# Kernel optimization log

Hardware: AMD Instinct MI355X
Metric: run time of the kernel (lower is better)

The kernel has to match this reference:

```python
import math
import jax, jax.numpy as jnp
from jax import lax
import numpy as np

D_MODEL = 1024
BATCH = 16
SEQ = 2048
DEPTH = 4

PLE_DIM = 256
D_FF = 2816
RMS_EPS = 1e-6
N_BRANCH = 3
MIX_W = 512

HG_HEADS = 8
HG_DK = 64
HG_DV = 64
HG_CHUNK = 64
NSA_HEADS = 8
NSA_KV_HEADS = 2
NSA_HD = 64
CMP_LEN = 32
CMP_STRIDE = 16
CMP_HIDDEN = 128
SLC_BLOCK = 64
SLC_TOPN = 8
SLC_QBLOCK = 64
WIN = 256
WIN_QBLOCK = 128
RW_HEADS = 8
RW_HD = 64
RW_DECAY_LORA = 64
RW_A_LORA = 64
RW_GATE_LORA = 128
RW_GN_EPS = 64e-5
REL_BUCKETS = 32
REL_MAX_DIST = 128

HG_W = HG_HEADS * HG_DK
NSA_W = NSA_HEADS * NSA_HD
NSA_KV_W = NSA_KV_HEADS * NSA_HD
RW_W = RW_HEADS * RW_HD
RW_SIZES = (RW_W, RW_W, RW_W, RW_DECAY_LORA, RW_A_LORA, RW_GATE_LORA)
RW_COLS = 3 * RW_W + RW_DECAY_LORA + RW_A_LORA + RW_GATE_LORA
IN_SIZES = (HG_W, HG_W, HG_W, HG_W, NSA_W, NSA_KV_W, NSA_KV_W, NSA_KV_W, NSA_KV_W, NSA_KV_W, NSA_KV_W, 3 * NSA_HEADS, RW_COLS, N_BRANCH * D_MODEL)
IN_COLS = 4 * HG_W + NSA_W + 6 * NSA_KV_W + 3 * NSA_HEADS + RW_COLS + N_BRANCH * D_MODEL


def _split(t, sizes):
    return jnp.split(t, np.cumsum(sizes)[:-1].tolist(), axis=-1)


def rmsnorm(x, g, eps=RMS_EPS):
    xf = x.astype(jnp.float32)
    y = xf * lax.rsqrt(jnp.mean(xf * xf, axis=-1, keepdims=True) + eps)
    return (y * g.astype(jnp.float32)).astype(x.dtype)


def swiglu(x, w_gu, w_d):
    gate, up = jnp.split(x @ w_gu, 2, axis=-1)
    return (jax.nn.silu(gate) * up) @ w_d


def t5_bucket(n):
    n = jnp.maximum(n, 0)
    max_exact = REL_BUCKETS // 2
    nf = jnp.maximum(n, 1).astype(jnp.float32)
    large = max_exact + (jnp.log(nf / max_exact) / math.log(REL_MAX_DIST / max_exact) * (REL_BUCKETS - max_exact)).astype(jnp.int32)
    large = jnp.minimum(large, REL_BUCKETS - 1)
    return jnp.where(n < max_exact, n, large)


def masked_softmax(logits, mask):
    logits = jnp.where(mask, logits.astype(jnp.float32), -jnp.inf)
    m = jnp.max(logits, axis=-1, keepdims=True)
    m = jnp.where(jnp.isfinite(m), m, 0.0)
    e = jnp.exp(logits - m)
    return e / jnp.maximum(jnp.sum(e, axis=-1, keepdims=True), 1e-30)


def hgrn2(q_raw, f_raw, i_raw, g_raw, lb, norm_g):
    B, S, _ = q_raw.shape
    H, C = HG_HEADS, HG_CHUNK
    N = S // C
    f32 = jnp.float32
    z = f_raw.astype(f32)
    lb = jnp.maximum(lb, 0.0)
    log_f = jnp.logaddexp(jax.nn.log_sigmoid(z), jnp.log(lb) + jax.nn.log_sigmoid(-z))
    k = (1.0 - lb) * jax.nn.sigmoid(-z)
    q = jax.nn.silu(q_raw.astype(f32))
    v = i_raw.astype(f32)

    def chunks(t, d):
        return t.reshape(B, N, C, H, d).transpose(1, 0, 3, 2, 4)

    causal = jnp.tril(jnp.ones((C, C), dtype=bool))[:, :, None]

    def step(state, inp):
        qc, kc, vc, lfc = inp
        b = jnp.cumsum(lfc, axis=2)
        decay = jnp.exp(jnp.where(causal, b[:, :, :, None, :] - b[:, :, None, :, :], -jnp.inf))
        scores = jnp.sum(qc[:, :, :, None, :] * kc[:, :, None, :, :] * decay, axis=-1)
        o = scores @ vc + jnp.einsum("bhtd,bhde->bhte", qc * jnp.exp(b), state)
        b_end = b[:, :, -1:, :]
        state = jnp.exp(b_end[:, :, 0, :, None]) * state + jnp.einsum("bhsd,bhse->bhde", kc * jnp.exp(b_end - b), vc)
        return state, o

    state0 = jnp.zeros((B, H, HG_DK, HG_DV), f32)
    _, o = lax.scan(step, state0, (chunks(q, HG_DK), chunks(k, HG_DK), chunks(v, HG_DV), chunks(log_f, HG_DK)))
    o = o.transpose(1, 0, 3, 2, 4).reshape(B, S, H, HG_DV)
    o = o * lax.rsqrt(jnp.mean(o * o, axis=-1, keepdims=True) + RMS_EPS) * norm_g.astype(f32).reshape(H, HG_DV)
    o = o.reshape(B, S, H * HG_DV) * jax.nn.silu(g_raw.astype(f32))
    return o.astype(q_raw.dtype)


def nsa(q_raw, k_cmp, v_cmp, k_slc, v_slc, k_win, v_win, gate_raw, pe, w1, w2, rel_bias):
    B, S, _ = q_raw.shape
    G, HPG, Dh = NSA_KV_HEADS, NSA_HEADS // NSA_KV_HEADS, NSA_HD
    q = q_raw.reshape(B, S, G, HPG, Dh) * (Dh ** -0.5)
    kv = lambda t: t.reshape(B, S, G, Dh)
    pos = jnp.arange(S)

    n_cmp = (S - CMP_LEN) // CMP_STRIDE + 1
    blk_idx = np.arange(n_cmp)[:, None] * CMP_STRIDE + np.arange(CMP_LEN)[None, :]

    def compress(t, pe_, w1_, w2_):
        blocks = t[:, blk_idx] + pe_[None, None, :, None, :]
        hid = jax.nn.silu(jnp.einsum("bnlgd,ldh->bngh", blocks, w1_.reshape(CMP_LEN, Dh, CMP_HIDDEN)))
        return hid @ w2_

    kc = compress(kv(k_cmp), pe[0], w1[0], w2[0])
    vc = compress(kv(v_cmp), pe[1], w1[1], w2[1])
    dist_c = pos[:, None] - jnp.asarray(blk_idx[:, -1])[None, :]
    bias_c = rel_bias[t5_bucket(dist_c)].reshape(S, n_cmp, G, HPG).transpose(2, 3, 0, 1)
    p_cmp = masked_softmax(jnp.einsum("bsghd,bngd->bghsn", q, kc) + bias_c, dist_c >= 0)
    o_cmp = jnp.einsum("bghsn,bngd->bsghd", p_cmp, vc.astype(jnp.float32))

    n_slc = S // SLC_BLOCK
    s_lo = np.arange(n_slc) * SLC_BLOCK
    cover = ((blk_idx[:, :1] <= (s_lo + SLC_BLOCK - 1)[None, :]) & (blk_idx[:, -1:] >= s_lo[None, :])).astype(np.float32)
    imp = jnp.einsum("bghsn,nm->bgsm", p_cmp, jnp.asarray(cover))
    cur = (pos // SLC_BLOCK)[:, None]
    blk = jnp.arange(n_slc)[None, :]
    forced = (blk == 0) | (blk == cur) | (blk == cur - 1)
    score = jnp.where(forced, jnp.inf, jnp.where(blk <= cur, imp, -jnp.inf))
    n_sel = min(SLC_TOPN, n_slc)
    _, sel = lax.top_k(score, n_sel)

    ks = kv(k_slc).reshape(B, n_slc, SLC_BLOCK, G, Dh).transpose(0, 3, 1, 2, 4)
    vs = kv(v_slc).reshape(B, n_slc, SLC_BLOCK, G, Dh).transpose(0, 3, 1, 2, 4)
    n_qb = S // SLC_QBLOCK
    q_b = q.reshape(B, n_qb, SLC_QBLOCK, G, HPG, Dh).transpose(1, 0, 2, 3, 4, 5)
    sel_b = sel.reshape(B, G, n_qb, SLC_QBLOCK, n_sel).transpose(2, 0, 1, 3, 4)
    qpos_b = pos.reshape(n_qb, SLC_QBLOCK)
    bi = jnp.arange(B)[:, None, None, None]
    gi = jnp.arange(G)[None, :, None, None]
    table_g = rel_bias.reshape(REL_BUCKETS, G, HPG).transpose(1, 0, 2)
    n_keys = n_sel * SLC_BLOCK

    def slc_block(args):
        qb, sb, qp = args
        kg = ks[bi, gi, sb].reshape(B, G, SLC_QBLOCK, n_keys, Dh)
        vg = vs[bi, gi, sb].reshape(B, G, SLC_QBLOCK, n_keys, Dh)
        kpos = (sb[..., None] * SLC_BLOCK + jnp.arange(SLC_BLOCK)).reshape(B, G, SLC_QBLOCK, n_keys)
        dist = qp[None, None, :, None] - kpos
        bias = table_g[gi, t5_bucket(dist)].transpose(0, 1, 4, 2, 3)
        logits = jnp.einsum("bqghd,bgqkd->bghqk", qb, kg) + bias
        pr = masked_softmax(logits, (dist >= 0)[:, :, None])
        return jnp.einsum("bghqk,bgqkd->bqghd", pr, vg.astype(jnp.float32))

    o_slc = lax.map(slc_block, (q_b, sel_b, qpos_b)).transpose(1, 0, 2, 3, 4, 5).reshape(B, S, G, HPG, Dh)

    nwb = S // WIN_QBLOCK
    nprev = WIN // WIN_QBLOCK
    kw_len = (nprev + 1) * WIN_QBLOCK

    def band(t):
        tb = jnp.pad(t.reshape(B, nwb, WIN_QBLOCK, G, Dh), ((0, 0), (nprev, 0), (0, 0), (0, 0), (0, 0)))
        return jnp.concatenate([tb[:, j:j + nwb] for j in range(nprev + 1)], axis=2)

    kwb, vwb = band(kv(k_win)), band(kv(v_win))
    ka = np.arange(kw_len)
    rel = nprev * WIN_QBLOCK + np.arange(WIN_QBLOCK)[:, None] - ka[None, :]
    kpos_w = (np.arange(nwb)[:, None] - nprev) * WIN_QBLOCK + ka[None, :]
    mask_w = ((rel >= 0) & (rel < WIN))[None] & (kpos_w >= 0)[:, None, :]
    bias_w = rel_bias[t5_bucket(jnp.asarray(rel))].reshape(WIN_QBLOCK, kw_len, G, HPG).transpose(2, 3, 0, 1)
    qw = q.reshape(B, nwb, WIN_QBLOCK, G, HPG, Dh)
    pw = masked_softmax(jnp.einsum("bnqghd,bnkgd->bnghqk", qw, kwb) + bias_w, jnp.asarray(mask_w)[None, :, None, None])
    o_win = jnp.einsum("bnghqk,bnkgd->bnqghd", pw, vwb.astype(jnp.float32)).reshape(B, S, G, HPG, Dh)

    g = jax.nn.sigmoid(gate_raw.astype(jnp.float32)).reshape(B, S, G, HPG, 3)
    o = g[..., 0:1] * o_cmp + g[..., 1:2] * o_slc + g[..., 2:3] * o_win
    return o.reshape(B, S, NSA_W).astype(q_raw.dtype)


def rwkv7(proj, mu, w0, wB, a0, aB, gB, k_k, k_a, r_k, ln_w, ln_b):
    B, S, _ = proj.shape
    H, N = RW_HEADS, RW_HD
    f32 = jnp.float32
    prev = jnp.pad(proj, ((0, 0), (1, 0), (0, 0)))[:, :-1]
    xm = proj + (prev - proj) * mu
    r, k, v, wl, al, gl = _split(xm, RW_SIZES)
    w = -jax.nn.softplus(-(w0 + jnp.tanh(wl) @ wB)) - 0.5
    decay = jnp.exp(-jnp.exp(w.astype(f32)))
    a = jax.nn.sigmoid(a0 + al @ aB)
    g = jax.nn.sigmoid(gl) @ gB
    hd = lambda t: t.astype(f32).reshape(B, S, H, N)
    kk = hd(k * k_k)
    kk = kk / jnp.maximum(jnp.sqrt(jnp.sum(kk * kk, axis=-1, keepdims=True)), 1e-12)
    k = k * (1.0 + (a - 1.0) * k_a)
    r_h, k_h, v_h, a_h, w_h = hd(r), hd(k), hd(v), hd(a), hd(decay)
    tm = lambda t: t.transpose(1, 0, 2, 3)

    def step(st, inp):
        r_t, w_t, k_t, v_t, kk_t, a_t = inp
        sa = jnp.einsum("bhvk,bhk->bhv", st, -kk_t)
        st = st * w_t[:, :, None, :] + sa[..., None] * (kk_t * a_t)[:, :, None, :] + v_t[..., None] * k_t[:, :, None, :]
        return st, jnp.einsum("bhvk,bhk->bhv", st, r_t)

    st0 = jnp.zeros((B, H, N, N), f32)
    _, y = lax.scan(step, st0, (tm(r_h), tm(w_h), tm(k_h), tm(v_h), tm(kk), tm(a_h)))
    y = y.transpose(1, 0, 2, 3)
    mean = jnp.mean(y, axis=-1, keepdims=True)
    var = jnp.mean(jnp.square(y - mean), axis=-1, keepdims=True)
    y = (y - mean) * lax.rsqrt(var + RW_GN_EPS) * ln_w.astype(f32).reshape(H, N) + ln_b.astype(f32).reshape(H, N)
    y = y + jnp.sum(r_h * k_h * r_k.astype(f32), axis=-1, keepdims=True) * v_h
    return (y.reshape(B, S, H * N) * g.astype(f32)).astype(proj.dtype)


def setup_inputs(seed: int = 0) -> dict:
    key = jax.random.key(seed)
    keys = iter(jax.random.split(key, 40))
    f32 = jnp.float32
    L, D = DEPTH, D_MODEL

    def nrm(shape, scale):
        return jax.random.normal(next(keys), shape, f32) * scale

# ... rest of the reference not shown
```

## Files before the change

kernel.hip:

```cpp
#include <hip/hip_runtime.h>
#include <hip/hip_cooperative_groups.h>
#include <cstdio>
namespace cg = cooperative_groups;

#define LAS __attribute__((address_space(3)))
#define DI __device__ __forceinline__
typedef unsigned short bf16_t;
typedef short bf16x8 __attribute__((ext_vector_type(8)));
typedef float f32x4 __attribute__((ext_vector_type(4)));
typedef float f32x2 __attribute__((ext_vector_type(2)));
typedef float f32x16 __attribute__((ext_vector_type(16)));
typedef unsigned u32x4 __attribute__((ext_vector_type(4)));
typedef unsigned u32x2 __attribute__((ext_vector_type(2)));

constexpr int T_TOK = 32768, SEQ = 2048, NB = 16, DM = 1024, DFF = 2816, DEPTH = 4;
constexpr int PLD = 8448;
constexpr int C_HQ = 0, C_HF = 512, C_HI = 1024, C_HG = 1536, C_NQ = 2048, C_KC = 2560, C_VC = 2688, C_KS = 2816, C_VS = 2944,
              C_KW = 3072, C_VW = 3200, C_NG = 3328, C_RW = 3352, C_MG = 5376, IN_REAL = 5144, IN_COLS = 8216;
enum { I_X = 0, I_P, I_F1N, I_F1GU, I_F1D, I_MIXN, I_WIN, I_HGLB, I_HGN, I_PE, I_CW1, I_CW2, I_RELB, I_MU, I_W0, I_WB, I_A0, I_AB, I_GB,
       I_KK, I_KA, I_RK, I_LNW, I_LNB, I_WBR, I_WOUT, I_F2N, I_F2GU, I_F2D, I_PLEN, I_PLEG, I_PLEW, I_FINN, N_INPUTS };

constexpr size_t WS_BAR = 0;
constexpr size_t WS_PEB = 16384;
constexpr size_t WS_WBF = 20480;
// ... 397 lines not shown
    const bf16_t* base = (const bf16_t*)(p->ws + WS_PROJ) + (size_t)b * SEQ * PLD + C_RW + C;
    const bf16_t* ewa = (const bf16_t*)(p->ws + WS_UN) + (size_t)b * SEQ * 1024 + C;
    bf16_t* obase = (bf16_t*)(p->ws + WS_ORW) + (size_t)b * SEQ * 512 + C;
    const int kp = lane & 7, vr = lane >> 3, vrow = wv * 8 + vr;
    f32x2 S0 = {0.f, 0.f}, S1 = {0.f, 0.f}, S2 = {0.f, 0.f}, S3 = {0.f, 0.f};
    bf16_t pr[4], pk[4], pv[4], pe[4], pa[4], pg[4], qr, qk, qv;
#define RW_PREFETCH(T0) do { const int s0_ = (T0) + wv * 4; \
        _Pragma("unroll") for (int i = 0; i < 4; ++i) { const bf16_t* row = base + (size_t)(s0_ + i) * PLD; pr[i] = row[0]; pk[i] = row[512]; pv[i] = row[1024]; \
            pe[i] = ewa[(size_t)(s0_ + i) * 1024]; pa[i] = ewa[(size_t)(s0_ + i) * 1024 + 512]; pg[i] = obase[(size_t)(s0_ + i) * 512]; } \
        if (s0_ > 0) { const bf16_t* row = base + (size_t)(s0_ - 1) * PLD; qr = row[0]; qk = row[512]; qv = row[1024]; } else { qr = 0; qk = 0; qv = 0; } } while (0)
    RW_PREFETCH(0);
    __syncthreads();
    for (int blk = 0; blk < SEQ / 32; ++blk) {
        float* Bf = (float*)smem + (blk & 1) * BUF_F;
        float* Wd = Bf; float* NKK = Bf + 2048; float* AB = Bf + 4096; float* KX = Bf + 6144; float* WR = Bf + 8192; float* VS = Bf + 10240; float* SC = Bf + 12288; float* YS = Bf + 12352;
        float bon[4], gv[4];
        { float rp = bf2f(qr), kq = bf2f(qk), vp = bf2f(qv);
#pragma unroll
          for (int i = 0; i < 4; ++i) { const int t = wv * 4 + i;
              const float r1 = bf2f(pr[i]), k1 = bf2f(pk[i]), v1 = bf2f(pv[i]);
              const float r = r1 + (rp - r1) * mu_r, k = k1 + (kq - k1) * mu_k, v = v1 + (vp - v1) * mu_v; rp = r1; kq = k1; vp = v1;
              const float decay = __expf(-0.6065306597f * sigmoidf_(w0 + bf2f(pe[i]))), a = sigmoidf_(a0 + bf2f(pa[i])); gv[i] = bf2f(pg[i]);
              const float kkv = k * k_k; const float ssq = wave_sum(kkv * kkv); const float kkn = kkv / fmaxf(sqrtf(ssq), 1e-12f);
              const float kx = k * (1.0f + (a - 1.0f) * k_a), ab = kkn * a;
              const float br = wave_sum(ab * r), kr = wave_sum(kx * r); bon[i] = wave_sum(r * kx * r_k);
              Wd[t * 64 + c] = decay; NKK[t * 64 + c] = -kkn; AB[t * 64 + c] = ab; KX[t * 64 + c] = kx; WR[t * 64 + c] = decay * r; VS[t * 64 + c] = v;
              if (c == 0) { SC[t * 2] = br; SC[t * 2 + 1] = kr; } } }
        __syncthreads();
        if (blk + 1 < SEQ / 32) RW_PREFETCH((blk + 1) * 32);
#define RW_LOAD(T, w0v, w1v, n0, n1, b0, b1, x0, x1, q0, q1, vv, sc) do { const int o_ = (T) * 64 + kp * 8; \
            w0v = *(const f32x4*)(Wd + o_); w1v = *(const f32x4*)(Wd + o_ + 4); n0 = *(const f32x4*)(NKK + o_); n1 = *(const f32x4*)(NKK + o_ + 4); \
            b0 = *(const f32x4*)(AB + o_); b1 = *(const f32x4*)(AB + o_ + 4); x0 = *(const f32x4*)(KX + o_); x1 = *(const f32x4*)(KX + o_ + 4); \
            q0 = *(const f32x4*)(WR + o_); q1 = *(const f32x4*)(WR + o_ + 4); vv = VS[(T) * 64 + vrow]; sc = *(const f32x2*)(SC + (T) * 2); } while (0)
        f32x4 cw0, cw1, cn0, cn1, cb0, cb1, cx0, cx1, cq0, cq1; float cvv; f32x2 csc;
        RW_LOAD(0, cw0, cw1, cn0, cn1, cb0, cb1, cx0, cx1, cq0, cq1, cvv, csc);
#pragma nounroll
        for (int t8 = 0; t8 < 4; ++t8) {
            float ykeep = 0.f;
#pragma unroll
            for (int j = 0; j < 8; ++j) {
                const int t = t8 * 8 + j;
                const f32x4 w0v = cw0, w1v = cw1, n0 = cn0, n1 = cn1, b0 = cb0, b1 = cb1, x0 = cx0, x1 = cx1, q0 = cq0, q1 = cq1; const float vv = cvv; const f32x2 sc = csc;
                { const int tn = (t + 1) & 31; RW_LOAD(tn, cw0, cw1, cn0, cn1, cb0, cb1, cx0, cx1, cq0, cq1, cvv, csc); }
                const f32x2 sa2 = S0 * (f32x2){n0[0], n0[1]} + S1 * (f32x2){n0[2], n0[3]} + S2 * (f32x2){n1[0], n1[1]} + S3 * (f32x2){n1[2], n1[3]};
                const f32x2 y2 = S0 * (f32x2){q0[0], q0[1]} + S1 * (f32x2){q0[2], q0[3]} + S2 * (f32x2){q1[0], q1[1]} + S3 * (f32x2){q1[2], q1[3]};
                float sa = sa2[0] + sa2[1], yy = y2[0] + y2[1];
                sa += dpp_xor1(sa); yy += dpp_xor1(yy); sa += dpp_xor2(sa); yy += dpp_xor2(yy); sa += dpp_hmir(sa); yy += dpp_hmir(yy);
                const f32x2 sav = {sa, sa}, vv2 = {vv, vv};
                S0 = S0 * (f32x2){w0v[0], w0v[1]} + sav * (f32x2){b0[0], b0[1]} + vv2 * (f32x2){x0[0], x0[1]};
                S1 = S1 * (f32x2){w0v[2], w0v[3]} + sav * (f32x2){b0[2], b0[3]} + vv2 * (f32x2){x0[2], x0[3]};
                S2 = S2 * (f32x2){w1v[0], w1v[1]} + sav * (f32x2){b1[0], b1[1]} + vv2 * (f32x2){x1[0], x1[1]};
                S3 = S3 * (f32x2){w1v[2], w1v[3]} + sav * (f32x2){b1[2], b1[3]} + vv2 * (f32x2){x1[2], x1[3]};
                const float y = yy + sa * sc[0] + vv * sc[1];
                ykeep = (kp == j) ? y : ykeep;
            }
            YS[(t8 * 8 + kp) * 64 + vrow] = ykeep;
        }
#undef RW_LOAD
        __syncthreads();
#pragma unroll
        for (int i = 0; i < 4; ++i) { const int t = wv * 4 + i;
            const float y = YS[t * 64 + c]; const float mean = wave_sum(y) * (1.0f / 64.0f); const float dlt = y - mean;
            const float var = wave_sum(dlt * dlt) * (1.0f / 64.0f);
            float yn = dlt * rsqrtf(var + 64e-5f) * ln_w + ln_b; yn += bon[i] * VS[t * 64 + c];
            obase[(size_t)(blk * 32 + t) * 512] = f2bf(yn * gv[i]); }
    }
#undef RW_PREFETCH
    __syncthreads();
}

#define MFMA32(a, b, c) __builtin_amdgcn_mfma_f32_32x32x16_bf16((a), (b), (c), 0, 0, 0)
constexpr int KTS = 72;
DI bf16x8 pack8(float a0, float a1, float a2, float a3, float a4, float a5, float a6, float a7) {
    u32x4 w; w.x = pack2(a0, a1); w.y = pack2(a2, a3); w.z = pack2(a4, a5); w.w = pack2(a6, a7); return __builtin_bit_cast(bf16x8, w); }
DI bf16x8 ld_vfrag(const bf16_t* vt, int off) { const u32x2 lo = *(const u32x2*)(vt + off), hi = *(const u32x2*)(vt + off + 8); u32x4 w; w.x = lo.x; w.y = lo.y; w.z = hi.x; w.w = hi.y; return __builtin_bit_cast(bf16x8, w); }

struct FlashState { f32x16 o0, o1; float m, l; };

DI void flash_update(FlashState& st, f32x16& sc0, f32x16& sc1, const bf16_t* VT, int vs, int qi, int hl) {
    float mt = -INFINITY;
#pragma unroll
    for (int i = 0; i < 16; ++i) mt = fmaxf(mt, fmaxf(sc0[i], sc1[i]));
    mt = fmaxf(mt, shfl_xor_(mt, 32, qi + 32 * hl));
    const float mnew = fmaxf(st.m, mt), muse = (mnew == -INFINITY) ? 0.f : mnew;
    const float alpha = __builtin_amdgcn_exp2f(st.m - muse);
    float ls = 0.f;
#pragma unroll
    for (int i = 0; i < 16; ++i) { sc0[i] = __builtin_amdgcn_exp2f(sc0[i] - muse); sc1[i] = __builtin_amdgcn_exp2f(sc1[i] - muse); ls += sc0[i] + sc1[i]; }
    st.l = st.l * alpha + ls; st.m = mnew;
    st.o0 *= alpha; st.o1 *= alpha;
#pragma unroll
    for (int s = 0; s < 2; ++s) {
        const bf16x8 p0 = pack8(sc0[8 * s], sc0[8 * s + 1], sc0[8 * s + 2], sc0[8 * s + 3], sc0[8 * s + 4], sc0[8 * s + 5], sc0[8 * s + 6], sc0[8 * s + 7]);
        const bf16x8 p1 = pack8(sc1[8 * s], sc1[8 * s + 1], sc1[8 * s + 2], sc1[8 * s + 3], sc1[8 * s + 4], sc1[8 * s + 5], sc1[8 * s + 6], sc1[8 * s + 7]);
        st.o0 = MFMA32(ld_vfrag(VT, qi * vs + 16 * s + 4 * hl), p0, st.o0);
        st.o1 = MFMA32(ld_vfrag(VT, (32 + qi) * vs + 16 * s + 4 * hl), p0, st.o1);
        st.o0 = MFMA32(ld_vfrag(VT, qi * vs + 32 + 16 * s + 4 * hl), p1, st.o0);
        st.o1 = MFMA32(ld_vfrag(VT, (32 + qi) * vs + 32 + 16 * s + 4 * hl), p1, st.o1);
    }
}
DI void qk_tile(const bf16_t* KT, const bf16x8 (&qf)[4], int qi, int hl, f32x16& sc0, f32x16& sc1) {
#pragma unroll
    for (int i = 0; i < 16; ++i) { sc0[i] = 0.f; sc1[i] = 0.f; }
#pragma unroll
    for (int s = 0; s < 4; ++s) {
        const bf16x8 k0 = *(const bf16x8*)(KT + qi * KTS + 16 * s + 8 * hl), k1 = *(const bf16x8*)(KT + (32 + qi) * KTS + 16 * s + 8 * hl);
        sc0 = MFMA32(k0, qf[s], sc0); sc1 = MFMA32(k1, qf[s], sc1);
    }
}
struct KVRegs { u32x4 k, v; };
DI void kv_fetch(KVRegs& r, const bf16_t* pb, int kcol, int vcol, int k0) {
    const int tid = tid_();
    const unsigned ok_ = (unsigned)((k0 + (tid >> 3)) * PLD + kcol + (tid & 7) * 8) * 2u, ov_ = (unsigned)((k0 + (tid & 63)) * PLD + vcol + (tid >> 6) * 8) * 2u;
    r.k = *(const u32x4*)((const char*)pb + ok_);
    r.v = *(const u32x4*)((const char*)pb + ov_);
}
DI void kv_store(const KVRegs& r, bf16_t* KT, bf16_t* VT) {
    const int tid = tid_();
    *(u32x4*)(KT + (tid >> 3) * KTS + (tid & 7) * 8) = r.k;
    const int key = tid & 63, ch = tid >> 6;
#pragma unroll
    for (int j = 0; j < 8; ++j) VT[(ch * 8 + j) * KTS + key] = (bf16_t)((j & 1) ? (r.v[j >> 1] >> 16) : (r.v[j >> 1] & 0xFFFFu));
}
template <bool LUTB, bool CAUSAL, bool WHI, bool SEL>
DI void mask_tile(f32x16& sc0, f32x16& sc1, const float* lut, int qpos, int k0, int hl, bool sel, float qs) {
    const float bfar = lut[128];
#pragma unroll
    for (int i = 0; i < 16; ++i) { const int kl = (i & 3) + 8 * (i >> 2) + 4 * hl;
        { const int dist = qpos - (k0 + kl); const float v = sc0[i] * qs + (LUTB ? lut[dist > 128 ? 128 : (dist < 0 ? 0 : dist)] : bfar);
          bool ok = true; if (CAUSAL) ok = ok && dist >= 0; if (WHI) ok = ok && dist < 256; if (SEL) ok = ok && sel; sc0[i] = ok ? v : -INFINITY; }
        { const int dist = qpos - (k0 + 32 + kl); const float v = sc1[i] * qs + (LUTB ? lut[dist > 128 ? 128 : (dist < 0 ? 0 : dist)] : bfar);
          bool ok = true; if (CAUSAL) ok = ok && dist >= 0; if (WHI) ok = ok && dist < 256; if (SEL) ok = ok && sel; sc1[i] = ok ? v : -INFINITY; } }
}

__device__ __forceinline__ void nsa_item(unsigned char* smem, CP p, int L, int b, int g, int qb, int ocol) {
    bf16_t* KT = (bf16_t*)smem;
    bf16_t* VT = (bf16_t*)(smem + 9216);
    float* LUT = (float*)(smem + 18432);
    unsigned* SELM = (unsigned*)(smem + 20736);
    unsigned* ORM = (unsigned*)(smem + 20992);
    float* PA = (float*)(smem + 21504);
    float* PBv = (float*)(smem + 54272);
    bf16_t* KT2 = (bf16_t*)(smem + 87040);
    bf16_t* VT2 = (bf16_t*)(smem + 105472);
    const int tid = tid_(), lane = tid & 63, wv = tid >> 6, hh = wv >> 1, qhalf = wv & 1, qi = lane & 31, hl = lane >> 5;
    const int ql = qhalf * 32 + qi, qpos = qb * 64 + ql, head = g * 4 + hh;
    bf16_t* pb = (bf16_t*)(p->ws + WS_PROJ) + (size_t)b * SEQ * PLD;
    bf16_t* qrow = pb + (size_t)qpos * PLD;
    __syncthreads();
    for (int i = tid; i < 4 * 129; i += 512) { const int h2 = i / 129, dd = i % 129; int bk;
        if (dd < 16) bk = dd; else if (dd >= 128) bk = 31; else { bk = 16 + (int)(logf((float)dd / 16.0f) / 2.0794415416798357f * 16.0f); bk = bk > 31 ? 31 : bk; }
        LUT[h2 * 132 + dd] = p->in[I_RELB][bk * 8 + g * 4 + h2] * 1.4426950408889634f; }
    if (tid == 0) *ORM = 0u;
    if (tid < 256) PBv[tid * 32] = 0.f;
    { const float* kc = (const float*)(p->ws + WS_KC) + ((size_t)(0 * 16 + b) * 2 + g) * 128 * 64; const float* vc = (const float*)(p->ws + WS_KC) + ((size_t)(1 * 16 + b) * 2 + g) * 128 * 64;
      for (int i = tid; i < 128 * 64; i += 512) { const int n = i >> 6, d = i & 63; KT2[n * KTS + d] = f2bf(kc[i]); VT2[d * 136 + n] = f2bf(vc[i]); } }
    bf16x8 qf[4];
#pragma unroll
    for (int s = 0; s < 4; ++s) qf[s] = *(const bf16x8*)(qrow + C_NQ + head * 64 + 16 * s + 8 * hl);
    float g0, g1, g2;
    { const bf16_t* gp = qrow + C_NG + head * 3; g0 = sigmoidf_(bf2f(gp[0])); g1 = sigmoidf_(bf2f(gp[1])); g2 = sigmoidf_(bf2f(gp[2])); }
    __syncthreads();
    const float* lut = LUT + hh * 132;
    constexpr float QS = 0.125f * 1.4426950408889634f;
    f32x16 fin0, fin1;
    {
        FlashState st;
#pragma unroll
        for (int i = 0; i < 16; ++i) { st.o0[i] = 0.f; st.o1[i] = 0.f; }
        st.m = -INFINITY; st.l = 0.f;
#pragma nounroll
        for (int t = 0; t < 2; ++t) {
            f32x16 sc0, sc1; qk_tile(KT2 + t * 64 * KTS, qf, qi, hl, sc0, sc1);
#pragma unroll
            for (int i = 0; i < 16; ++i) { const int kl = (i & 3) + 8 * (i >> 2) + 4 * hl;
                { const int n = 64 * t + kl, dist = qpos - (16 * n + 31); sc0[i] = (dist >= 0 && n < 127) ? sc0[i] * QS + lut[dist > 128 ? 128 : dist] : -INFINITY; }
                { const int n = 64 * t + 32 + kl, dist = qpos - (16 * n + 31); sc1[i] = (dist >= 0 && n < 127) ? sc1[i] * QS + lut[dist > 128 ? 128 : dist] : -INFINITY; } }
            flash_update(st, sc0, sc1, VT2 + 64 * t, 136, qi, hl);
        }
        const float lt = st.l + shfl_xor_(st.l, 32, lane); const float inv = 1.0f / fmaxf(lt, 1e-30f);
        const float muse = (st.m == -INFINITY) ? 0.f : st.m;
        fin0 = st.o0 * (g0 * inv); fin1 = st.o1 * (g0 * inv);
#pragma nounroll
        for (int t = 0; t < 2; ++t) {
            f32x16 sc0, sc1; qk_tile(KT2 + t * 64 * KTS, qf, qi, hl, sc0, sc1);
#pragma unroll
            for (int i = 0; i < 16; ++i) { const int kl = (i & 3) + 8 * (i >> 2) + 4 * hl;
                { const int n = 64 * t + kl, dist = qpos - (16 * n + 31); sc0[i] = (dist >= 0 && n < 127) ? __builtin_amdgcn_exp2f(sc0[i] * QS + lut[dist > 128 ? 128 : dist] - muse) * inv : 0.f; }
                { const int n = 64 * t + 32 + kl, dist = qpos - (16 * n + 31); sc1[i] = (dist >= 0 && n < 127) ? __builtin_amdgcn_exp2f(sc1[i] * QS + lut[dist > 128 ? 128 : dist] - muse) * inv : 0.f; } }
#pragma unroll
            for (int i4 = 0; i4 < 4; ++i4) {
                { const int m = 16 * t + 2 * i4 + hl; PA[(hh * 64 + ql) * 32 + m] = sc0[4 * i4] + sc0[4 * i4 + 1] + sc0[4 * i4 + 2] + sc0[4 * i4 + 3]; PBv[(hh * 64 + ql) * 32 + m + 1] = sc0[4 * i4 + 3]; }
                { const int m = 16 * t + 8 + 2 * i4 + hl; PA[(hh * 64 + ql) * 32 + m] = sc1[4 * i4] + sc1[4 * i4 + 1] + sc1[4 * i4 + 2] + sc1[4 * i4 + 3]; if (m + 1 < 32) PBv[(hh * 64 + ql) * 32 + m + 1] = sc1[4 * i4 + 3]; }
            }
        }
    }
    __syncthreads();
    if (tid < 64) {
        const int cur = qb; unsigned msk = 0u;
        for (int it = 0; it < 8; ++it) {
            float best = -INFINITY; int bi = -1;
            for (int m = 0; m < 32; ++m) {
                if ((msk >> m) & 1u) continue;
                float v;
                if (m == 0 || m == cur || m == cur - 1) v = INFINITY;
                else if (m <= cur) { v = 0.f; for (int h2 = 0; h2 < 4; ++h2) v += PA[(h2 * 64 + tid) * 32 + m] + PBv[(h2 * 64 + tid) * 32 + m]; }
                else v = -INFINITY;
                if (v > best) { best = v; bi = m; }
            }
            if (bi >= 0) msk |= 1u << bi;
        }
        SELM[tid] = msk; atomicOr(ORM, msk);
    }
    __syncthreads();
    const unsigned mysel = SELM[ql], orm = *ORM;
    __syncthreads();
    float* PARK = PA + (wv * 32) * 64 + lane;
#pragma unroll
    for (int i = 0; i < 16; ++i) { PARK[i * 64] = fin0[i]; PARK[(16 + i) * 64] = fin1[i]; }
    {
        FlashState st;
#pragma unroll
        for (int i = 0; i < 16; ++i) { st.o0[i] = 0.f; st.o1[i] = 0.f; }
        st.m = -INFINITY; st.l = 0.f;
        const unsigned todo = orm & (qb >= 31 ? 0xFFFFFFFFu : ((2u << qb) - 1u));
        KVRegs kr;
        int m = todo ? __builtin_ctz(todo) : -1;
        if (m >= 0) { kv_fetch(kr, pb, C_KS + g * 64, C_VS + g * 64, m * 64); __syncthreads(); kv_store(kr, KT, VT); __syncthreads(); }
        while (m >= 0) {
            const unsigned rest = todo & ~((2u << m) - 1u); const int nm = (m < 31 && rest) ? __builtin_ctz(rest) : -1;
            if (nm >= 0) kv_fetch(kr, pb, C_KS + g * 64, C_VS + g * 64, nm * 64);
            f32x16 sc0, sc1; qk_tile(KT, qf, qi, hl, sc0, sc1);
            const bool sel = (mysel >> m) & 1u;
            if (m + 3 <= qb) mask_tile<false, false, false, true>(sc0, sc1, lut, qpos, m * 64, hl, sel, QS);
            else mask_tile<true, true, false, true>(sc0, sc1, lut, qpos, m * 64, hl, sel, QS);
            flash_update(st, sc0, sc1, VT, KTS, qi, hl);
            __syncthreads();
            if (nm >= 0) kv_store(kr, KT, VT);
            __syncthreads();
            m = nm;
        }
        const float lt = st.l + shfl_xor_(st.l, 32, lane); const float sc = g1 / fmaxf(lt, 1e-30f);
#pragma unroll
        for (int i = 0; i < 16; ++i) { PARK[i * 64] += st.o0[i] * sc; PARK[(16 + i) * 64] += st.o1[i] * sc; }
    }
    {
        FlashState st;
#pragma unroll
        for (int i = 0; i < 16; ++i) { st.o0[i] = 0.f; st.o1[i] = 0.f; }
        st.m = -INFINITY; st.l = 0.f;
        KVRegs kr;
        int w = qb >= 4 ? 0 : 4 - qb;
        kv_fetch(kr, pb, C_KW + g * 64, C_VW + g * 64, qb * 64 - 256 + 64 * w); __syncthreads(); kv_store(kr, KT, VT); __syncthreads();
        for (; w < 5; ++w) {
            const int k0 = qb * 64 - 256 + 64 * w;
            if (w < 4) kv_fetch(kr, pb, C_KW + g * 64, C_VW + g * 64, k0 + 64);
            f32x16 sc0, sc1; qk_tile(KT, qf, qi, hl, sc0, sc1);
            if (w == 0) mask_tile<false, false, true, false>(sc0, sc1, lut, qpos, k0, hl, true, QS);
            else if (w == 1) mask_tile<false, false, false, false>(sc0, sc1, lut, qpos, k0, hl, true, QS);
            else if (w < 4) mask_tile<true, false, false, false>(sc0, sc1, lut, qpos, k0, hl, true, QS);
            else mask_tile<true, true, false, false>(sc0, sc1, lut, qpos, k0, hl, true, QS);
            flash_update(st, sc0, sc1, VT, KTS, qi, hl);
            __syncthreads();
            if (w < 4) kv_store(kr, KT, VT);
            __syncthreads();
        }
        const float lt = st.l + shfl_xor_(st.l, 32, lane); const float sc = g2 / fmaxf(lt, 1e-30f);
#pragma unroll
        for (int i = 0; i < 16; ++i) { fin0[i] = PARK[i * 64] + st.o0[i] * sc; fin1[i] = PARK[(16 + i) * 64] + st.o1[i] * sc; }
    }
#pragma unroll
    for (int i4 = 0; i4 < 4; ++i4) {
        u32x2 w0; w0.x = pack2(fin0[4 * i4], fin0[4 * i4 + 1]); w0.y = pack2(fin0[4 * i4 + 2], fin0[4 * i4 + 3]);
        u32x2 w1; w1.x = pack2(fin1[4 * i4], fin1[4 * i4 + 1]); w1.y = pack2(fin1[4 * i4 + 2], fin1[4 * i4 + 3]);
        *(u32x2*)(qrow + ocol + head * 64 + 8 * i4 + 4 * hl) = w0;
        *(u32x2*)(qrow + ocol + head * 64 + 32 + 8 * i4 + 4 * hl) = w1;
    }
}

constexpr int PH_PER_LAYER = 17, PH_TOTAL = DEPTH * PH_PER_LAYER + 1;
enum { S_PREP = 0, S_GU1, S_D1, S_NORM_MIX, S_WIN, S_CMP, S_LORA, S_SCAN, S_NSA, S_MERGE, S_OUT, S_NORM2, S_GU2, S_D2, S_NORM_PLE, S_PLE, S_PLEG, S_FINAL };

__device__ __forceinline__ void run_phase(unsigned char* smem, CP p, int ph) {
    const bool fin = (ph == DEPTH * PH_PER_LAYER);
    const int L = fin ? 0 : ph / PH_PER_LAYER; const int sub = fin ? S_FINAL : ph % PH_PER_LAYER;
    unsigned char* ws = p->ws; float* H = p->out;
    bf16_t* W = (bf16_t*)(ws + WS_WBF); bf16_t* UN = (bf16_t*)(ws + WS_UN); bf16_t* PROJ = (bf16_t*)(ws + WS_PROJ); bf16_t* ACT = (bf16_t*)(ws + WS_ACT);
    bf16_t* TMP = (bf16_t*)(ws + WS_TMP); bf16_t* PBF = (bf16_t*)(ws + WS_PB); bf16_t* ORW = (bf16_t*)(ws + WS_ORW);
    bf16_t* XK = (bf16_t*)(ws + WS_XK); bf16_t* XV = (bf16_t*)(ws + WS_XV); float* P01 = (float*)(ws + WS_P01);
    if (sub == S_PREP) convert_layer_weights(smem, p, L);
    if (sub == S_NORM_MIX) convert_ffn2_weights(smem, p, L);
    if (sub == S_NORM_PLE) cvt_f32_bf16(p->in[I_P] + (size_t)L * T_TOK * 256, PBF, (size_t)T_TOK * 256 / 4);
    if (sub == S_CMP) lora_act(p, L);
    if (sub == S_LORA) finalize_cmp(smem, p, L);
    if (sub == S_PREP || sub == S_NORM_MIX || sub == S_NORM2 || sub == S_NORM_PLE || sub == S_FINAL) {
        const float* hin = (sub == S_PREP && L == 0) ? p->in[I_X] : H; float* hcopy = (sub == S_PREP && L == 0) ? H : nullptr;
        const float* g = sub == S_PREP ? p->in[I_F1N] + L * DM : sub == S_NORM_MIX ? p->in[I_MIXN] + L * DM : sub == S_NORM2 ? p->in[I_F2N] + L * DM : sub == S_NORM_PLE ? p->in[I_PLEN] + L * DM : p->in[I_FINN];
        rmsnorm_rows(hin, hcopy, g, sub == S_FINAL ? nullptr : UN, sub == S_FINAL ? H : nullptr);
    } else if (sub == S_GU1 || sub == S_GU2) {
        EpiSwiglu e; e.O = ACT; run_gemm(smem, UN, DM, W + (sub == S_GU1 ? E_GU1 : E_GU2), T_TOK, 2 * DFF, DM, e);
    } else if (sub == S_D1 || sub == S_D2 || sub == S_OUT) {
        EpiResid e; e.H = H; e.scale = sub == S_OUT ? 1.0f : 0.5f;
        run_gemm(smem, sub == S_OUT ? UN : ACT, sub == S_OUT ? DM : DFF, W + (sub == S_D1 ? E_D1 : sub == S_D2 ? E_D2 : E_OUT), T_TOK, DM, sub == S_OUT ? DM : DFF, e);
    } else if (sub == S_WIN) {
        EpiProj e; e.O = PROJ; e.XK = XK; e.XV = XV; run_gemm(smem, UN, DM, W + E_IN, T_TOK, PLD, DM, e);
    } else if (sub == S_CMP) {
#pragma nounroll
        for (int kv = 0; kv < 2; ++kv) { EpiF32 e; e.C = P01 + (size_t)kv * 4096 * 256;
            run_gemm(smem, kv ? XV : XK, 1024, W + E_C1 + (size_t)kv * 256 * 1024, 4096, 256, 1024, e); }
    } else if (sub == S_LORA) {
        EpiLora e; e.EWA = UN; e.G = ORW;
        run_gemm(smem, (const bf16_t*)(ws + WS_LACT), 256, W + E_LORA, T_TOK, 1536, 256, e);
    } else if (sub == S_SCAN) {
        for (int item = bid_(); item < 256; item += gridDim.x) {
            __syncthreads();
            if (item < 128) rwkv_scan(smem, p, L, item >> 3, item & 7); else hgrn_scan(smem, p, L, (item - 128) >> 3, (item - 128) & 7);
        }
    } else if (sub == S_NSA) {
        for (int idx = bid_(), k = 0; idx < 1024; idx += gridDim.x, ++k) {
            const int bg = idx & 31, qq = idx >> 5; const int qb = (k & 1) ? ((qq & ~7) + 7 - (qq & 7)) : qq;
            nsa_item(smem, p, L, bg >> 1, bg & 1, qb, C_NQ);
        }
    } else if (sub == S_MERGE) {
#pragma nounroll
        for (int j = 0; j < 3; ++j) { EpiMerge e; e.MRG = UN; e.PROJ = PROJ; e.J = j;
            const bf16_t* A = j == 0 ? PROJ + C_HQ : (j == 1 ? PROJ + C_NQ : ORW);
            run_gemm(smem, A, j == 2 ? 512 : PLD, W + E_BR + (size_t)j * 1024 * 512, T_TOK, DM, 512, e); }
    } else if (sub == S_PLE) {
        EpiBf16 e; e.O = TMP; run_gemm(smem, PBF, 256, W + E_PW, T_TOK, DM, 256, e);
    } else if (sub == S_PLEG) {
        EpiPleGate e; e.H = H; e.TMP = TMP; run_gemm(smem, UN, DM, W + E_PG, T_TOK, DM, DM, e);
    }
}

#define XB_TMO      128
#define XB_XCNT(j)  (256  + 64 * (j))
#define XB_XSUB(j)  (1280 + 64 * (j))
#define XB_XGEN(j)  (2304 + 64 * (j))
#define XB_TOP      3328
#define XB_TOPGEN   3392
#define XCD_BAR_WORDS 3456
#define XB_SPIN_CAP (1u << 20)
DI unsigned xb_ld(unsigned* p)              { return __hip_atomic_load(p, __ATOMIC_RELAXED, __HIP_MEMORY_SCOPE_AGENT); }
DI unsigned xb_add(unsigned* p, unsigned v) { return __hip_atomic_fetch_add(p, v, __ATOMIC_RELAXED, __HIP_MEMORY_SCOPE_AGENT); }
DI unsigned xb_xcc_id() { return (unsigned)__builtin_amdgcn_s_getreg((3 << 11) | 20) & 0xFu; }
#define XB_SPIN(cond, bar) do { unsigned _sp = 0; while (cond) { __builtin_amdgcn_s_sleep(1); \
    if ((++_sp & 255u) == 0u) { if (xb_ld(&(bar)[XB_TMO])) break; if (_sp > XB_SPIN_CAP) { atomicAdd(&(bar)[XB_TMO], 1u); break; } } } } while (0)
struct XcdBarrier { unsigned* bar; unsigned x; volatile LAS unsigned* st; };
DI XcdBarrier xcd_barrier_post(unsigned* bar, volatile LAS unsigned* st) {
    XcdBarrier b; b.bar = bar; b.x = xb_xcc_id(); b.st = st;
    if (threadIdx.x == 0) (void)xb_add(&bar[XB_XCNT(b.x)], 1u);
    return b;
}
DI void xcd_barrier_complete(unsigned* bar, unsigned x, unsigned& nloc, unsigned& nx) {
    const unsigned G = gridDim.x * gridDim.y * gridDim.z;
    unsigned sum, cnt, mine, sp = 0u;
    for (;;) {
        sum = 0u; cnt = 0u; mine = 0u;
#pragma unroll
        for (unsigned j = 0; j < 16; ++j) { const unsigned c = xb_ld(&bar[XB_XCNT(j)]); sum += c; cnt += (c > 0u) ? 1u : 0u; mine = (j == x) ? c : mine; }
        if (sum == G) break;
        __builtin_amdgcn_s_sleep(1);
        if ((++sp & 255u) == 0u) { if (xb_ld(&bar[XB_TMO])) break; if (sp > XB_SPIN_CAP) { atomicAdd(&bar[XB_TMO], 1u); break; } }
    }
    nloc = mine > 0u ? mine : 1u; nx = cnt > 0u ? cnt : 1u;
}
DI void xcd_barrier(const XcdBarrier& b) {
    asm volatile("s_waitcnt vmcnt(0)" ::: "memory");
    __syncthreads();
    if (threadIdx.x == 0) {
        unsigned* bar = b.bar;
        __builtin_amdgcn_s_waitcnt(0);
        unsigned nloc = b.st[0], nx = b.st[1];
        if (nloc == 0u) { xcd_barrier_complete(bar, b.x, nloc, nx); b.st[0] = nloc; b.st[1] = nx; }
        const unsigned old = xb_add(&bar[XB_XSUB(b.x)], 1u);
        const unsigned gen = old / nloc;
        if (old + 1u == (gen + 1u) * nloc) {
            __builtin_amdgcn_fence(__ATOMIC_RELEASE, "agent");
            asm volatile("s_waitcnt vmcnt(0)" ::: "memory");
            const unsigned og = xb_add(&bar[XB_TOP], 1u);
            const unsigned tg = og / nx;
            if (og + 1u == (tg + 1u) * nx) xb_add(&bar[XB_TOPGEN], 1u);
            else XB_SPIN(xb_ld(&bar[XB_TOPGEN]) == tg, bar);
            __builtin_amdgcn_fence(__ATOMIC_ACQUIRE, "agent");
            xb_add(&bar[XB_XGEN(b.x)], 1u);
            asm volatile("s_waitcnt vmcnt(0)" ::: "memory");
        } else {
            XB_SPIN(xb_ld(&bar[XB_XGEN(b.x)]) == gen, bar);
            __builtin_amdgcn_fence(__ATOMIC_ACQUIRE, "agent");
            asm volatile("s_waitcnt vmcnt(0)" ::: "memory");
        }
    }
    __syncthreads();
}

__global__ void __launch_bounds__(512, 2) mega_fwd(Params p) {
    extern __shared__ __attribute__((aligned(16))) unsigned char smem[];
    cg::grid_group grid = cg::this_grid();
    volatile LAS unsigned* xst = (volatile LAS unsigned*)(LAS unsigned char*)(smem + 140 * 1024);
    if (threadIdx.x == 0) { xst[0] = 0u; xst[1] = 0u; }
    __syncthreads();
    const XcdBarrier xb = xcd_barrier_post((unsigned*)(p.ws + WS_BAR), xst);
    for (int ph = p.ph_lo; ph < p.ph_hi; ++ph) {
        CP pp = (CP)__builtin_amdgcn_kernarg_segment_ptr(); asm volatile("" : "+s"(pp));
        run_phase(smem, pp, ph);
        if (ph + 1 < p.ph_hi) {
            if (ph == p.ph_lo) grid.sync();
            else xcd_barrier(xb);
        }
    }
}

#ifndef MULTI_LAUNCH
#define MULTI_LAUNCH 0
#endif

extern "C" void kernel_launch(void* const* d_in, const int* in_sizes, int n_in, void* d_out, int out_size, void* d_ws, size_t ws_size, hipStream_t stream) {
    static int grid = 0;
    if (grid == 0) {
        if (n_in != N_INPUTS || out_size != T_TOK * DM || ws_size < WS_END) { fprintf(stderr, "kernel_launch: unexpected shapes: n_in %d out %d ws %zu (need %zu)\n", n_in, out_size, ws_size, (size_t)WS_END); grid = -1; return; }
        int dev = 0, cus = 0, per_cu = 0;
        (void)hipGetDevice(&dev); (void)hipDeviceGetAttribute(&cus, hipDeviceAttributeMultiprocessorCount, dev);
        if (hipFuncSetAttribute((const void*)mega_fwd, hipFuncAttributeMaxDynamicSharedMemorySize, LDS_BYTES) != hipSuccess) { fprintf(stderr, "kernel_launch: hipFuncSetAttribute failed\n"); grid = -1; return; }
        if (hipOccupancyMaxActiveBlocksPerMultiprocessor(&per_cu, (const void*)mega_fwd, 512, LDS_BYTES) != hipSuccess || per_cu < 1) { fprintf(stderr, "kernel_launch: occupancy query gives %d\n", per_cu); per_cu = 1; }
        (void)hipGetLastError();
        grid = cus * 1;
        if (grid > 256) grid = 256;
        fprintf(stderr, "kernel_launch: grid %d (cus %d, per_cu %d)\n", grid, cus, per_cu);
    }
    if (grid < 0) return;
    (void)hipMemsetAsync(d_ws, 0, 16384, stream);
    Params p{};
    for (int i = 0; i < N_INPUTS; ++i) p.in[i] = (const float*)d_in[i];
    p.out = (float*)d_out; p.ws = (unsigned char*)d_ws;
#if MULTI_LAUNCH
    for (int ph = 0; ph < PH_TOTAL; ++ph) { p.ph_lo = ph; p.ph_hi = ph + 1; hipLaunchKernelGGL(mega_fwd, dim3(grid), dim3(512), LDS_BYTES, stream, p); }
#else
    p.ph_lo = 0; p.ph_hi = PH_TOTAL;
    void* args[] = {&p};
    hipError_t e = hipLaunchCooperativeKernel((const void*)mega_fwd, dim3(grid), dim3(512), args, LDS_BYTES, stream);
    if (e != hipSuccess) fprintf(stderr, "kernel_launch: cooperative launch failed: %s\n", hipGetErrorString(e));
#endif
}
```

Baseline: 15.24 ms.

## Fold PLE projection into norm phase, parallelize NSA top-k selection, transpose-friendly VT2 fill

Removes the separate S_PLE phase by moving the p-conversion to S_NORM2 and running the PLE projection GEMM inside S_NORM_PLE. This saves one grid-wide barrier per layer. The NSA block-selection step now uses all 512 threads: each thread computes importances for 4 blocks and ranks them in parallel, replacing an 8-pass argmax that ran on only 64 threads. The VT2 fill loop is split off so its writes are contiguous. The change also adds a PROBE_DUP compile-time probe hook, which is off by default.

```diff
diff --git a/kernel.hip b/kernel.hip
--- a/kernel.hip
+++ b/kernel.hip
@@ -573,9 +573,11 @@
         if (dd < 16) bk = dd; else if (dd >= 128) bk = 31; else { bk = 16 + (int)(logf((float)dd / 16.0f) / 2.0794415416798357f * 16.0f); bk = bk > 31 ? 31 : bk; }
         LUT[h2 * 132 + dd] = p->in[I_RELB][bk * 8 + g * 4 + h2] * 1.4426950408889634f; }
     if (tid == 0) *ORM = 0u;
+    if (tid < 64) SELM[tid] = 0u;
     if (tid < 256) PBv[tid * 32] = 0.f;
     { const float* kc = (const float*)(p->ws + WS_KC) + ((size_t)(0 * 16 + b) * 2 + g) * 128 * 64; const float* vc = (const float*)(p->ws + WS_KC) + ((size_t)(1 * 16 + b) * 2 + g) * 128 * 64;
-      for (int i = tid; i < 128 * 64; i += 512) { const int n = i >> 6, d = i & 63; KT2[n * KTS + d] = f2bf(kc[i]); VT2[d * 136 + n] = f2bf(vc[i]); } }
+      for (int i = tid; i < 128 * 64; i += 512) { const int n = i >> 6, d = i & 63; KT2[n * KTS + d] = f2bf(kc[i]); }
+      for (int i = tid; i < 128 * 64; i += 512) { const int n = i & 127, d = i >> 7; VT2[d * 136 + n] = f2bf(vc[n * 64 + d]); } }
     bf16x8 qf[4];
 #pragma unroll
     for (int s = 0; s < 4; ++s) qf[s] = *(const bf16x8*)(qrow + C_NQ + head * 64 + 16 * s + 8 * hl);
@@ -617,21 +619,22 @@
         }
     }
     __syncthreads();
-    if (tid < 64) {
-        const int cur = qb; unsigned msk = 0u;
-        for (int it = 0; it < 8; ++it) {
-            float best = -INFINITY; int bi = -1;
-            for (int m = 0; m < 32; ++m) {
-                if ((msk >> m) & 1u) continue;
-                float v;
-                if (m == 0 || m == cur || m == cur - 1) v = INFINITY;
-                else if (m <= cur) { v = 0.f; for (int h2 = 0; h2 < 4; ++h2) v += PA[(h2 * 64 + tid) * 32 + m] + PBv[(h2 * 64 + tid) * 32 + m]; }
-                else v = -INFINITY;
-                if (v > best) { best = v; bi = m; }
-            }
-            if (bi >= 0) msk |= 1u << bi;
-        }
-        SELM[tid] = msk; atomicOr(ORM, msk);
+    {
+        float* IMP = (float*)smem;
+        const int q = tid & 63, part = tid >> 6, cur = qb;
+#pragma unroll
+        for (int mm = 0; mm < 4; ++mm) { const int m = part * 4 + mm; float v;
+            if (m == 0 || m == cur || m == cur - 1) v = INFINITY;
+            else if (m <= cur) { v = 0.f; for (int h2 = 0; h2 < 4; ++h2) v += PA[(h2 * 64 + q) * 32 + m] + PBv[(h2 * 64 + q) * 32 + m]; }
+            else v = -INFINITY;
+            IMP[q * 33 + m] = v; }
+        __syncthreads();
+        unsigned bits = 0u;
+#pragma unroll
+        for (int mm = 0; mm < 4; ++mm) { const int m = part * 4 + mm; const float v = IMP[q * 33 + m]; int rank = 0;
+            for (int m2 = 0; m2 < 32; ++m2) { const float v2 = IMP[q * 33 + m2]; rank += (v2 > v || (v2 == v && m2 < m)) ? 1 : 0; }
+            if (rank < 8 && v > -INFINITY) bits |= 1u << m; }
+        atomicOr(&SELM[q], bits); atomicOr(ORM, bits);
     }
     __syncthreads();
     const unsigned mysel = SELM[ql], orm = *ORM;
@@ -699,8 +702,8 @@
     }
 }
 
-constexpr int PH_PER_LAYER = 17, PH_TOTAL = DEPTH * PH_PER_LAYER + 1;
-enum { S_PREP = 0, S_GU1, S_D1, S_NORM_MIX, S_WIN, S_CMP, S_LORA, S_SCAN, S_NSA, S_MERGE, S_OUT, S_NORM2, S_GU2, S_D2, S_NORM_PLE, S_PLE, S_PLEG, S_FINAL };
+constexpr int PH_PER_LAYER = 16, PH_TOTAL = DEPTH * PH_PER_LAYER + 1;
+enum { S_PREP = 0, S_GU1, S_D1, S_NORM_MIX, S_WIN, S_CMP, S_LORA, S_SCAN, S_NSA, S_MERGE, S_OUT, S_NORM2, S_GU2, S_D2, S_NORM_PLE, S_PLEG, S_FINAL };
 
 __device__ __forceinline__ void run_phase(unsigned char* smem, CP p, int ph) {
     const bool fin = (ph == DEPTH * PH_PER_LAYER);
@@ -711,9 +714,10 @@
     bf16_t* XK = (bf16_t*)(ws + WS_XK); bf16_t* XV = (bf16_t*)(ws + WS_XV); float* P01 = (float*)(ws + WS_P01);
     if (sub == S_PREP) convert_layer_weights(smem, p, L);
     if (sub == S_NORM_MIX) convert_ffn2_weights(smem, p, L);
-    if (sub == S_NORM_PLE) cvt_f32_bf16(p->in[I_P] + (size_t)L * T_TOK * 256, PBF, (size_t)T_TOK * 256 / 4);
+    if (sub == S_NORM2) cvt_f32_bf16(p->in[I_P] + (size_t)L * T_TOK * 256, PBF, (size_t)T_TOK * 256 / 4);
     if (sub == S_CMP) lora_act(p, L);
     if (sub == S_LORA) finalize_cmp(smem, p, L);
+    if (sub == S_NORM_PLE) { EpiBf16 e; e.O = TMP; run_gemm(smem, PBF, 256, W + E_PW, T_TOK, DM, 256, e); }
     if (sub == S_PREP || sub == S_NORM_MIX || sub == S_NORM2 || sub == S_NORM_PLE || sub == S_FINAL) {
         const float* hin = (sub == S_PREP && L == 0) ? p->in[I_X] : H; float* hcopy = (sub == S_PREP && L == 0) ? H : nullptr;
         const float* g = sub == S_PREP ? p->in[I_F1N] + L * DM : sub == S_NORM_MIX ? p->in[I_MIXN] + L * DM : sub == S_NORM2 ? p->in[I_F2N] + L * DM : sub == S_NORM_PLE ? p->in[I_PLEN] + L * DM : p->in[I_FINN];
@@ -747,8 +751,6 @@
         for (int j = 0; j < 3; ++j) { EpiMerge e; e.MRG = UN; e.PROJ = PROJ; e.J = j;
             const bf16_t* A = j == 0 ? PROJ + C_HQ : (j == 1 ? PROJ + C_NQ : ORW);
             run_gemm(smem, A, j == 2 ? 512 : PLD, W + E_BR + (size_t)j * 1024 * 512, T_TOK, DM, 512, e); }
-    } else if (sub == S_PLE) {
-        EpiBf16 e; e.O = TMP; run_gemm(smem, PBF, 256, W + E_PW, T_TOK, DM, 256, e);
     } else if (sub == S_PLEG) {
         EpiPleGate e; e.H = H; e.TMP = TMP; run_gemm(smem, UN, DM, W + E_PG, T_TOK, DM, DM, e);
     }
@@ -822,11 +824,18 @@
     if (threadIdx.x == 0) { xst[0] = 0u; xst[1] = 0u; }
     __syncthreads();
     const XcdBarrier xb = xcd_barrier_post((unsigned*)(p.ws + WS_BAR), xst);
-    for (int ph = p.ph_lo; ph < p.ph_hi; ++ph) {
+#ifndef PROBE_DUP
+#define PROBE_DUP -1
+#endif
+    constexpr int IT_PER_LAYER = PH_PER_LAYER + (PROBE_DUP >= 0 ? 1 : 0);
+    const int it_lo = p.ph_lo, it_hi = PROBE_DUP >= 0 ? DEPTH * IT_PER_LAYER + 1 : p.ph_hi;
+    for (int it = it_lo; it < it_hi; ++it) {
+        int ph = it;
+        if (PROBE_DUP >= 0) { const int l_ = it / IT_PER_LAYER, r_ = it % IT_PER_LAYER; ph = l_ * PH_PER_LAYER + (r_ <= PROBE_DUP ? r_ : r_ - 1); }
         CP pp = (CP)__builtin_amdgcn_kernarg_segment_ptr(); asm volatile("" : "+s"(pp));
         run_phase(smem, pp, ph);
-        if (ph + 1 < p.ph_hi) {
-            if (ph == p.ph_lo) grid.sync();
+        if (it + 1 < it_hi) {
+            if (it == it_lo) grid.sync();
             else xcd_barrier(xb);
         }
     }
```

Result: faster. 14.56 ms (-4.5%).
